# Optimization experiments

Hardware: AMD Instinct MI355X
Metric: run time of the kernel (lower is better)

Reference implementation:

```python
"""Hybrid streaming-encoder residual block (chunk-causal, CHUNK=64 frames).

Inputs: x (BATCH, SEQ, D_MODEL) float32, p (DEPTH, BATCH, SEQ, 256) float32 per-layer
embeddings, plus per-layer parameters stacked on a leading DEPTH axis.
Output: (BATCH, SEQ, D_MODEL).

Per layer:
  h = RMSNorm(x); one combined projection h @ W_in -> columns for
    [conv-branch x | B | C | GLA q | k | v | output gate | forget-gate low-rank | merge gate A | merge gate B]
  branch A: short gated conv  yA = W_Aout(B * causal_dwconv3(C * xin))
  branch B: gated linear attention (GLA), chunked, chunk-causal
  mix = sigmoid(gA) * yA + sigmoid(gB) * yB ; x += RMSNorm(mix @ W_o)
  x += RMSNorm(SwiGLU(RMSNorm(x)))
  x += RMSNorm(sigmoid(RMSNorm(x) @ W_pg) * (p[i] @ W_pp))
"""
import jax, jax.numpy as jnp
from jax import lax
import numpy as np

D_MODEL = 2048
BATCH = 4
SEQ = 2048
DEPTH = 1

CHUNK = 64
PLE_DIM = 256
EPS = 1e-6

MIX_A = D_MODEL // 2
CONV_WIDTH = 3

MIX_B = D_MODEL // 2
GLA_HEADS = 4
GLA_DK_TOTAL = MIX_B // 2
GLA_DK = GLA_DK_TOTAL // GLA_HEADS
GLA_DV = MIX_B // GLA_HEADS
GLA_GATE_RANK = 16
GLA_TAU = 16.0

D_FF = ((8 * D_MODEL // 3 + 255) // 256) * 256

IN_SPLITS = (MIX_A, MIX_A, MIX_A,
             GLA_DK_TOTAL, GLA_DK_TOTAL, MIX_B, MIX_B, GLA_GATE_RANK,
             D_MODEL, D_MODEL)
IN_COLS = sum(IN_SPLITS)


def rms_norm(x, gain):
    xf = x.astype(jnp.float32)
    y = xf * lax.rsqrt(jnp.mean(xf * xf, axis=-1, keepdims=True) + EPS)
    return (y * gain.astype(jnp.float32)).astype(x.dtype)


def short_conv_branch(u_x, u_b, u_c, conv_w, w_out):
    u = u_c * u_x
    y = lax.conv_general_dilated(
        u, conv_w[:, None, :].astype(u.dtype), window_strides=(1,),
        padding=[(CONV_WIDTH - 1, 0)],
        dimension_numbers=('NWC', 'WIO', 'NWC'),
        feature_group_count=MIX_A)
    return (u_b * y) @ w_out


def gla_branch(q, k, v, og, a_lr, w_alpha_up, b_alpha_up, head_gain, w_out):
    out_dtype = v.dtype
    bsz, seq = q.shape[0], q.shape[1]
    n = seq // CHUNK
    f32 = jnp.float32
    z = a_lr.astype(f32) @ w_alpha_up.astype(f32) + b_alpha_up.astype(f32)
    log_a = jax.nn.log_sigmoid(z) / GLA_TAU
    shp_k = (bsz, n, CHUNK, GLA_HEADS, GLA_DK)
    q = q.astype(f32).reshape(shp_k) * (GLA_DK ** -0.5)
    k = k.astype(f32).reshape(shp_k)
    v = v.astype(f32).reshape(bsz, n, CHUNK, GLA_HEADS, GLA_DV)
    b = jnp.cumsum(log_a.reshape(shp_k), axis=2)
    b_last = b[:, :, -1:]
    mid = b[:, :, CHUNK // 2:CHUNK // 2 + 1]
    a_fwd = jnp.einsum('bnthd,bnshd->bnhts', q * jnp.exp(b - mid), k * jnp.exp(mid - b))
    a_rev = jnp.einsum('bnthd,bnshd->bnhts', q * jnp.exp(mid - b), k * jnp.exp(b - mid))
    lower = jnp.tril(jnp.ones((CHUNK, CHUNK), dtype=bool))
    att = jnp.where(lower, a_fwd, a_rev)
    o_intra = jnp.einsum('bnhts,bnshv->bnthv', att, v)
    u_c = jnp.einsum('bnshd,bnshv->bnhdv', k * jnp.exp(b_last - b), v)
    decay = jnp.exp(b_last[:, :, 0])

    def step(state, inp):
        dec, upd = inp
        return dec[..., None] * state + upd, state

    s0 = jnp.zeros((bsz, GLA_HEADS, GLA_DK, GLA_DV), f32)
    _, s_in = lax.scan(step, s0, (jnp.moveaxis(decay, 1, 0), jnp.moveaxis(u_c, 1, 0)))
    s_in = jnp.moveaxis(s_in, 0, 1)
    o_inter = jnp.einsum('bnthd,bnhdv->bnthv', q * jnp.exp(b), s_in)
    o = (o_intra + o_inter).reshape(bsz, seq, GLA_HEADS, GLA_DV)
    o = o * lax.rsqrt(jnp.mean(o * o, axis=-1, keepdims=True) + EPS) * head_gain.astype(f32)
    o = o.reshape(bsz, seq, MIX_B) * jax.nn.silu(og.astype(f32))
    return o.astype(out_dtype) @ w_out


def setup_inputs(seed: int = 0) -> dict:
    key = jax.random.key(seed)
    ks = jax.random.split(key, 24)
    f32 = jnp.float32

    def nrm(k, shape, scale):
        return jax.random.normal(k, shape, f32) * scale

    def gain(k, dim):
        return 1.0 + 0.05 * jax.random.normal(k, (DEPTH, dim), f32)

    return {
        "x": nrm(ks[0], (BATCH, SEQ, D_MODEL), 1.0),
        "p": nrm(ks[1], (DEPTH, BATCH, SEQ, PLE_DIM), 1.0),
        "w_in": nrm(ks[2], (DEPTH, D_MODEL, IN_COLS), D_MODEL ** -0.5),
        "conv_w": nrm(ks[3], (DEPTH, CONV_WIDTH, MIX_A), CONV_WIDTH ** -0.5),
        "w_a_out": nrm(ks[4], (DEPTH, MIX_A, D_MODEL), MIX_A ** -0.5),
        "w_alpha_up": nrm(ks[5], (DEPTH, GLA_GATE_RANK, GLA_DK_TOTAL), GLA_GATE_RANK ** -0.5),
        "b_alpha_up": nrm(ks[6], (DEPTH, GLA_DK_TOTAL), 0.1),
        "gla_head_gain": gain(ks[7], GLA_DV),
        "w_b_out": nrm(ks[8], (DEPTH, MIX_B, D_MODEL), MIX_B ** -0.5),
        "w_mix_out": nrm(ks[9], (DEPTH, D_MODEL, D_MODEL), D_MODEL ** -0.5),
        "g_pre_mix": gain(ks[10], D_MODEL),
        "g_post_mix": gain(ks[11], D_MODEL),
        "g_pre_ffn": gain(ks[12], D_MODEL),
        "g_post_ffn": gain(ks[13], D_MODEL),
        "w_ff_gate": nrm(ks[14], (DEPTH, D_MODEL, D_FF), D_MODEL ** -0.5),
        "w_ff_up": nrm(ks[15], (DEPTH, D_MODEL, D_FF), D_MODEL ** -0.5),
        "w_ff_down": nrm(ks[16], (DEPTH, D_FF, D_MODEL), D_FF ** -0.5),
        "g_pre_ple": gain(ks[17], D_MODEL),
        "g_post_ple": gain(ks[18], D_MODEL),
        "w_ple_gate": nrm(ks[19], (DEPTH, D_MODEL, D_MODEL), D_MODEL ** -0.5),
        "w_ple_proj": nrm(ks[20], (DEPTH, PLE_DIM, D_MODEL), PLE_DIM ** -0.5),
    }


def reference(x, p, w_in, conv_w, w_a_out, w_alpha_up, b_alpha_up, gla_head_gain,
              w_b_out, w_mix_out, g_pre_mix, g_post_mix, g_pre_ffn, g_post_ffn,
              w_ff_gate, w_ff_up, w_ff_down, g_pre_ple, g_post_ple,
              w_ple_gate, w_ple_proj):
    split_idx = [int(c) for c in np.cumsum(IN_SPLITS)[:-1]]
    for i in range(DEPTH):
        h = rms_norm(x, g_pre_mix[i])
        proj = h @ w_in[i]
        (a_x, a_b, a_c, q, k, v, og, a_lr, gate_a, gate_b) = jnp.split(proj, split_idx, axis=-1)
        y_a = short_conv_branch(a_x, a_b, a_c, conv_w[i], w_a_out[i])
        y_b = gla_branch(q, k, v, og, a_lr, w_alpha_up[i], b_alpha_up[i],
                         gla_head_gain[i], w_b_out[i])
        mix = jax.nn.sigmoid(gate_a) * y_a + jax.nn.sigmoid(gate_b) * y_b
        x = x + rms_norm(mix @ w_mix_out[i], g_post_mix[i])
        h = rms_norm(x, g_pre_ffn[i])
        f = (jax.nn.silu(h @ w_ff_gate[i]) * (h @ w_ff_up[i])) @ w_ff_down[i]
        x = x + rms_norm(f, g_post_ffn[i])
        h = rms_norm(x, g_pre_ple[i])
        e = jax.nn.sigmoid(h @ w_ple_gate[i]) * (p[i] @ w_ple_proj[i])
        x = x + rms_norm(e, g_post_ple[i])
    return x
```

## Files before the change

kernel.hip:

```cpp
#include <hip/hip_runtime.h>
#include <hip/hip_cooperative_groups.h>
#include <cstdio>
namespace cg = cooperative_groups;

#define LAS __attribute__((address_space(3)))
typedef unsigned short bf16_t;
typedef short bf16x8 __attribute__((ext_vector_type(8)));
typedef float f32x4 __attribute__((ext_vector_type(4)));
typedef unsigned u32x4 __attribute__((ext_vector_type(4)));
typedef unsigned u32x2 __attribute__((ext_vector_type(2)));

constexpr int M_ = 8192, D_ = 2048, SEQ_ = 2048, NPROJ = 10240, FF_ = 5632, NFF1 = 11264, WIN_LD = 10256;
constexpr int C_AX = 0, C_AB = 1024, C_AC = 2048, C_Q = 3072, C_K = 3584, C_V = 4096, C_OG = 5120, C_GA = 6144, C_GB = 8192;
constexpr float EPS_ = 1e-6f;
constexpr int LDS_BYTES = 131072;

constexpr size_t WS_WIN = 0;
constexpr size_t WS_WAO = WS_WIN + (size_t)NPROJ * 2048 * 2;
constexpr size_t WS_WBO = WS_WAO + (size_t)2048 * 1024 * 2;
constexpr size_t WS_WMIX = WS_WBO + (size_t)2048 * 1024 * 2;
constexpr size_t WS_WFF1 = WS_WMIX + (size_t)2048 * 2048 * 2;
constexpr size_t WS_WDN = WS_WFF1 + (size_t)NFF1 * 2048 * 2;
constexpr size_t WS_WPG = WS_WDN + (size_t)2048 * FF_ * 2;
constexpr size_t WS_WPP = WS_WPG + (size_t)2048 * 2048 * 2;
constexpr size_t WS_H = WS_WPP + (size_t)2048 * 256 * 2;
constexpr size_t WS_PROJ = WS_H + (size_t)M_ * 2048 * 2;
constexpr size_t WS_ALR = WS_PROJ + (size_t)M_ * NPROJ * 2;
constexpr size_t WS_DEC = WS_ALR + (size_t)M_ * 16 * 4;
constexpr size_t WS_PART = WS_DEC + (size_t)512 * 128 * 4;
constexpr size_t WS_PBF = WS_PART + (size_t)M_ * 32 * 4;
constexpr size_t WS_END = WS_PBF + (size_t)M_ * 256 * 2;
constexpr size_t WS_T = WS_PROJ;
constexpr size_t WS_GU = WS_PROJ + (size_t)64 * 1024 * 1024;

__device__ __forceinline__ unsigned pk2(float lo, float hi) { unsigned r; asm("v_cvt_pk_bf16_f32 %0, %1, %2" : "=v"(r) : "v"(lo), "v"(hi)); return r; }
__device__ __forceinline__ float bflo(unsigned w) { return __uint_as_float(w << 16); }
__device__ __forceinline__ float bfhi(unsigned w) { return __uint_as_float(w & 0xffff0000u); }
__device__ __forceinline__ float bf2f(bf16_t b) { return __uint_as_float(((unsigned)b) << 16); }
__device__ __forceinline__ float sigmoidf_(float x) { return __builtin_amdgcn_rcpf(1.0f + __expf(-x)); }
__device__ __forceinline__ float wave_sum(float v) {
#pragma unroll
    for (int o = 1; o < 64; o <<= 1) v += __shfl_xor(v, o);
    return v;
}
__device__ __forceinline__ float dot4(f32x4 a, f32x4 b) { return (a.x * b.x + a.y * b.y) + (a.z * b.z + a.w * b.w); }
__device__ __forceinline__ void unpack8(u32x4 w, float (&f)[8]) {
    f[0] = bflo(w.x); f[1] = bfhi(w.x); f[2] = bflo(w.y); f[3] = bfhi(w.y); f[4] = bflo(w.z); f[5] = bfhi(w.z); f[6] = bflo(w.w); f[7] = bfhi(w.w);
}
__device__ __forceinline__ bf16x8 pack8(const float (&f)[8]) {
    u32x4 w; w.x = pk2(f[0], f[1]); w.y = pk2(f[2], f[3]); w.z = pk2(f[4], f[5]); w.w = pk2(f[6], f[7]);
    return __builtin_bit_cast(bf16x8, w);
}
#define LDS_WAIT() asm volatile("s_waitcnt lgkmcnt(0)" ::: "memory")

namespace pg8 {
constexpr int BM = 256, BK = 64, HALF = 128, HTB = HALF * BK * 2, NXCD = 8, WGM = 8;
__device__ __forceinline__ int lds_byte(int r, int c) { const int st = (r >> 4) * 2 + (c >> 5), rr = r & 15, cc = c & 31, ob = rr * 64 + cc * 2; return st * 1024 + (ob ^ (((ob >> 9) & 1) << 5)); }
__device__ __forceinline__ void stage_rc(int b, int& R, int& C) { const int st = b / 1024, sb = b % 1024, swz = sb ^ (((sb >> 9) & 1) << 5); R = (st >> 1) * 16 + swz / 64; C = (st & 1) * 32 + (swz % 64) / 2; }
__device__ __forceinline__ int perm32(int rho) { const int n = rho >> 4, i = rho & 15; return 8 * (i >> 2) + 4 * n + (i & 3); }

struct Unit { int pm, pn; };
struct Gemm { const bf16_t* A; const bf16_t* Bt; int lda, ldb, M, N, K; };

struct StaticOrder {
    int nM, nN, nwg, G, c;
    __device__ void init(int M, int N, int G_, int c_) { nM = M / BM; nN = N / BM; nwg = nM * nN; G = G_; c = c_; }
    __device__ bool next(int i, Unit& u) const {
        const long L = (long)i * G + c; if (L >= nwg) return false;
        int wgid = (int)L; { const int q = nwg / NXCD, r = nwg % NXCD, xcd = wgid % NXCD, off = wgid / NXCD; wgid = (xcd < r ? xcd * (q + 1) : r * (q + 1) + (xcd - r) * q) + off; }
        const int nig = WGM * nN, gid = wgid / nig, fm = gid * WGM, gsz = (nM - fm) < WGM ? (nM - fm) : WGM;
        u.pm = fm + ((wgid % nig) % gsz); u.pn = (wgid % nig) / gsz; return true;
    }
};

template <class Epi>
__device__ __forceinline__ void gemm_phase(LAS unsigned char* lds, const Gemm g, const StaticOrder& S, const Epi& E) {
    const int tid = threadIdx.x, wid = __builtin_amdgcn_readfirstlane(tid >> 6), lane = tid & 63, wr = wid >> 2, wc = wid & 3, fr = lane & 15, fq = lane >> 4;
    const int K = g.K, nt = K / BK;
    unsigned voffA[2], voffB[2];
#pragma unroll
    for (int i = 0; i < 2; ++i) { int R, C; stage_rc(tid * 16 + i * 8192, R, C); const int Rb = Epi::PERM ? ((R & ~31) + perm32(R & 31)) : R;
        voffA[i] = (unsigned)(R * g.lda + C) * 2u; voffB[i] = (unsigned)(Rb * g.ldb + C) * 2u; }
    const size_t kstep = (size_t)(BK * 2);
    const size_t hstepA = (size_t)HALF * g.lda * 2, hstepB = (size_t)HALF * g.ldb * 2;
    const size_t tstepA = 2 * hstepA, tstepB = 2 * hstepB;
    const unsigned ldsw = (unsigned)wid * 1024u;
    const int aoff = lds_byte(wr * 64 + fr, fq * 8), boff = lds_byte(wc * 32 + fr, fq * 8);
#define PG8_SA(b, h) (((b) * 2 + (h)) * HTB)
#define PG8_SB(b, h) ((4 + (b) * 2 + (h)) * HTB)
#define PG8_STAGE(bufoff, gbase, voff) do { _Pragma("unroll") for (int _i = 0; _i < 2; ++_i) \
        __builtin_amdgcn_global_load_lds((const unsigned*)((const char*)(gbase) + (voff)[_i]), (LAS unsigned*)(lds + (bufoff) + ldsw + _i * 8192), 16, 0, 0); } while (0)
#define PG8_LDA(dst, b, h) do { _Pragma("unroll") for (int m = 0; m < 4; ++m) _Pragma("unroll") for (int k = 0; k < 2; ++k) dst[m][k] = *(const LAS bf16x8*)(lds + PG8_SA(b, h) + aoff + m * 2048 + k * 1024); } while (0)
#define PG8_LDB(dst, b, h) do { _Pragma("unroll") for (int n = 0; n < 2; ++n) _Pragma("unroll") for (int k = 0; k < 2; ++k) dst[n][k] = *(const LAS bf16x8*)(lds + PG8_SB(b, h) + boff + n * 2048 + k * 1024); } while (0)
#define PG8_MMA(ai, bj, At, Bt) do { __builtin_amdgcn_s_setprio(1); _Pragma("unroll") for (int m = 0; m < 4; ++m) _Pragma("unroll") for (int n = 0; n < 2; ++n) _Pragma("unroll") for (int k = 0; k < 2; ++k) \
        acc[ai][bj][m][n] = __builtin_amdgcn_mfma_f32_16x16x32_bf16(Bt[n][k], At[m][k], acc[ai][bj][m][n], 0, 0, 0); __builtin_amdgcn_s_setprio(0); } while (0)
#define PG8_WAIT_V(n) asm volatile("s_waitcnt vmcnt(" #n ")" ::: "memory")
#define PG8_WAIT_L(n) asm volatile("s_waitcnt lgkmcnt(" #n ")" ::: "memory")
#define PG8_BAR __builtin_amdgcn_s_barrier()
#define PG8_SCHED __builtin_amdgcn_sched_barrier(0)
    Unit cur, nxt; int ui = 0;
    if (!S.next(0, cur)) return;
    f32x4 acc[2][2][4][2];
#pragma unroll
    for (int a = 0; a < 2; ++a)
#pragma unroll
        for (int b = 0; b < 2; ++b)
#pragma unroll
            for (int m = 0; m < 4; ++m)
#pragma unroll
                for (int n = 0; n < 2; ++n) acc[a][b][m][n] = (f32x4){0.f, 0.f, 0.f, 0.f};
    bf16x8 At[4][2], B0[2][2], B1[2][2];
    const char* cA = (const char*)g.A + (size_t)cur.pm * tstepA; const char* cB = (const char*)g.Bt + (size_t)cur.pn * tstepB;
    PG8_STAGE(PG8_SB(0, 0), cB, voffB); PG8_STAGE(PG8_SA(0, 0), cA, voffA); PG8_STAGE(PG8_SB(0, 1), cB + hstepB, voffB); PG8_STAGE(PG8_SA(0, 1), cA + hstepA, voffA);
    if (wr == 1) PG8_BAR;
    PG8_WAIT_V(4); PG8_BAR;
    PG8_STAGE(PG8_SB(1, 0), cB + kstep, voffB); PG8_STAGE(PG8_SA(1, 0), cA + kstep, voffA); PG8_STAGE(PG8_SB(1, 1), cB + hstepB + kstep, voffB);
    PG8_WAIT_V(6); PG8_BAR;
    for (;;) {
        const bool has_next = S.next(ui + 1, nxt);
        const char* nA = has_next ? (const char*)g.A + (size_t)nxt.pm * tstepA : cA; const char* nB = has_next ? (const char*)g.Bt + (size_t)nxt.pn * tstepB : cB;
        for (int t = 0; t < nt; t += 2) {
            const bool last = (t == nt - 2);
            const char* a1 = cA + (size_t)(t + 1) * kstep;
            const char* a2 = last ? nA : cA + (size_t)(t + 2) * kstep; const char* b2 = last ? nB : cB + (size_t)(t + 2) * kstep;
            const char* a3 = a2 + kstep; const char* b3 = b2 + kstep;
            PG8_LDB(B0, 0, 0); PG8_SCHED; PG8_LDA(At, 0, 0); PG8_STAGE(PG8_SA(1, 1), a1 + hstepA, voffA);
            PG8_WAIT_L(8); PG8_BAR; PG8_WAIT_L(0); PG8_MMA(0, 0, At, B0); PG8_BAR; PG8_SCHED;
            PG8_LDB(B1, 0, 1); PG8_STAGE(PG8_SB(0, 0), b2, voffB);
            PG8_BAR; PG8_WAIT_L(0); PG8_MMA(0, 1, At, B1); PG8_BAR;
            PG8_LDA(At, 0, 1); PG8_STAGE(PG8_SA(0, 0), a2, voffA);
            PG8_BAR; PG8_WAIT_L(0); PG8_MMA(1, 0, At, B0); PG8_BAR; PG8_SCHED;
            PG8_STAGE(PG8_SB(0, 1), b2 + hstepB, voffB);
            PG8_WAIT_V(6); PG8_BAR; PG8_MMA(1, 1, At, B1); PG8_BAR;
            PG8_LDB(B0, 1, 0); PG8_SCHED; PG8_LDA(At, 1, 0); PG8_STAGE(PG8_SA(0, 1), a2 + hstepA, voffA);
            PG8_WAIT_L(8); PG8_BAR; PG8_WAIT_L(0); PG8_MMA(0, 0, At, B0); PG8_BAR; PG8_SCHED;
            PG8_LDB(B1, 1, 1); PG8_STAGE(PG8_SB(1, 0), b3, voffB);
            PG8_BAR; PG8_WAIT_L(0); PG8_MMA(0, 1, At, B1); PG8_BAR;
            PG8_LDA(At, 1, 1); PG8_STAGE(PG8_SA(1, 0), a3, voffA);
            PG8_BAR; PG8_WAIT_L(0); PG8_MMA(1, 0, At, B0); PG8_BAR; PG8_SCHED;
            PG8_STAGE(PG8_SB(1, 1), b3 + hstepB, voffB);
            PG8_WAIT_V(6); PG8_BAR; PG8_MMA(1, 1, At, B1); PG8_BAR;
        }
        E(acc, cur.pm, cur.pn, wr, wc, fr, fq);
        if (!has_next) break;
#pragma unroll
        for (int a = 0; a < 2; ++a)
#pragma unroll
            for (int b = 0; b < 2; ++b)
#pragma unroll
                for (int m = 0; m < 4; ++m)
#pragma unroll
                    for (int n = 0; n < 2; ++n) acc[a][b][m][n] = (f32x4){0.f, 0.f, 0.f, 0.f};
        cur = nxt; cA = nA; cB = nB; ++ui;
    }
    PG8_WAIT_V(0);
    if (wr == 0) PG8_BAR;
    PG8_BAR;
#undef PG8_SA
#undef PG8_SB
#undef PG8_STAGE
#undef PG8_LDA
#undef PG8_LDB
#undef PG8_MMA
#undef PG8_WAIT_V
#undef PG8_WAIT_L
#undef PG8_BAR
#undef PG8_SCHED
}
}

enum { EP_BF16 = 0, EP_GATE = 1, EP_GATEADD = 2, EP_F32PART = 3, EP_SWIGLU = 4, EP_F32 = 5, EP_SIGMUL = 6 };
template <int MODE> struct Epi {
    static constexpr bool PERM = (MODE == EP_BF16 || MODE == EP_GATE || MODE == EP_GATEADD || MODE == EP_SWIGLU);
    void* out; int ldo;
    const void* aux; int ldaux;
    float* tmp;
    float* part;
    __device__ __forceinline__ void operator()(const f32x4 (&acc)[2][2][4][2], int pm, int pn, int wr, int wc, int fr, int fq) const {
        const int row0 = pm * 256 + wr * 64 + fr;
        const int cl = 32 * wc + (PERM ? 8 * fq : 4 * fq);
#pragma unroll
        for (int ai = 0; ai < 2; ++ai)
#pragma unroll
        for (int m = 0; m < 4; ++m) {
            const size_t r = (size_t)(row0 + ai * 128 + m * 16);
            if constexpr (MODE == EP_SWIGLU) {
                u32x4 w; unsigned ww[4];
#pragma unroll
                for (int n = 0; n < 2; ++n) { const f32x4 g = acc[ai][0][m][n], u = acc[ai][1][m][n]; float v[4];
#pragma unroll
                    for (int j = 0; j < 4; ++j) v[j] = g[j] * sigmoidf_(g[j]) * u[j];
                    ww[2 * n] = pk2(v[0], v[1]); ww[2 * n + 1] = pk2(v[2], v[3]); }
                w.x = ww[0]; w.y = ww[1]; w.z = ww[2]; w.w = ww[3];
                *(u32x4*)((bf16_t*)out + r * ldo + pn * 128 + cl) = w;
            } else {
                float ss = 0.f;
#pragma unroll
                for (int bj = 0; bj < 2; ++bj) {
                    const int c = pn * 256 + bj * 128 + cl;
                    if constexpr (MODE == EP_BF16) {
                        const f32x4 a0 = acc[ai][bj][m][0], a1 = acc[ai][bj][m][1]; u32x4 w;
                        w.x = pk2(a0[0], a0[1]); w.y = pk2(a0[2], a0[3]); w.z = pk2(a1[0], a1[1]); w.w = pk2(a1[2], a1[3]);
                        *(u32x4*)((bf16_t*)out + r * ldo + c) = w;
                    } else if constexpr (MODE == EP_GATE || MODE == EP_GATEADD) {
                        const u32x4 gw = *(const u32x4*)((const bf16_t*)aux + r * ldaux + c); float gt[8]; unpack8(gw, gt);
                        f32x4 v0, v1; const f32x4 a0 = acc[ai][bj][m][0], a1 = acc[ai][bj][m][1];
#pragma unroll
                        for (int j = 0; j < 4; ++j) { v0[j] = a0[j] * sigmoidf_(gt[j]); v1[j] = a1[j] * sigmoidf_(gt[4 + j]); }
                        float* tp = tmp + r * 2048 + c;
                        if constexpr (MODE == EP_GATE) { *(f32x4*)tp = v0; *(f32x4*)(tp + 4) = v1; }
                        else { const f32x4 t0 = *(const f32x4*)tp, t1 = *(const f32x4*)(tp + 4); v0 += t0; v1 += t1; u32x4 w;
                            w.x = pk2(v0[0], v0[1]); w.y = pk2(v0[2], v0[3]); w.z = pk2(v1[0], v1[1]); w.w = pk2(v1[2], v1[3]);
                            *(u32x4*)((bf16_t*)out + r * ldo + c) = w; }
                    } else {
#pragma unroll
                        for (int n = 0; n < 2; ++n) { f32x4 a = acc[ai][bj][m][n]; float* op = (float*)out + r * ldo + c + 16 * n;
                            if constexpr (MODE == EP_SIGMUL) { const f32x4 t = *(const f32x4*)((const float*)aux + r * ldaux + c + 16 * n);
#pragma unroll
                                for (int j = 0; j < 4; ++j) a[j] = sigmoidf_(a[j]) * t[j]; }
                            *(f32x4*)op = a;
                            if constexpr (MODE != EP_F32) ss += dot4(a, a); }
                    }
                }
                if constexpr (MODE == EP_F32PART || MODE == EP_SIGMUL) {
                    ss += __shfl_xor(ss, 16); ss += __shfl_xor(ss, 32);
                    if (fq == 0) part[r * 32 + pn * 4 + wc] = ss;
                }
            }
        }
    }
};

struct Params {
    const float *x, *p, *w_in, *conv_w, *w_a_out, *w_alpha_up, *b_alpha_up, *head_gain, *w_b_out, *w_mix_out,
                *g_pre_mix, *g_post_mix, *g_pre_ffn, *g_post_ffn, *w_ff_gate, *w_ff_up, *w_ff_down, *g_pre_ple, *g_post_ple, *w_ple_gate, *w_ple_proj;
    float* out; unsigned char* ws;
};

__device__ __forceinline__ void tr_item(const float* src, int ld_src, bf16_t* dst, int ldd, LAS float* scr, int lane) {
#pragma unroll 8
    for (int i = 0; i < 32; ++i) { const int kk = 2 * i + (lane >> 5); scr[kk * 33 + (lane & 31)] = src[(size_t)kk * ld_src + (lane & 31)]; }
    LDS_WAIT();
    const int c = lane & 7;
#pragma unroll
    for (int j = 0; j < 4; ++j) { const int n = (lane >> 3) + 8 * j; const LAS float* s = scr + (8 * c) * 33 + n;
        u32x4 o; o.x = pk2(s[0 * 33], s[1 * 33]); o.y = pk2(s[2 * 33], s[3 * 33]); o.z = pk2(s[4 * 33], s[5 * 33]); o.w = pk2(s[6 * 33], s[7 * 33]);
        *(u32x4*)(dst + (size_t)n * ldd + 8 * c) = o; }
    LDS_WAIT();
}

__device__ __forceinline__ void row_pass(const float* T, const float* part, const float* xin, float* xout, bf16_t* H, const float* gpost, const float* gpre, int m, int lane) {
    f32x4 v[8];
    const f32x4* xr = (const f32x4*)(xin + (size_t)m * D_) + lane;
    if (T) {
        float ps = lane < 32 ? part[(size_t)m * 32 + lane] : 0.f;
        const float rs = rsqrtf(wave_sum(ps) * (1.0f / D_) + EPS_);
        const f32x4* tr = (const f32x4*)(T + (size_t)m * D_) + lane; const f32x4* gp = (const f32x4*)gpost + lane;
#pragma unroll
        for (int j = 0; j < 8; ++j) { const f32x4 t = tr[64 * j], xv = xr[64 * j], g = gp[64 * j]; v[j] = xv + t * rs * g; }
    } else {
#pragma unroll
        for (int j = 0; j < 8; ++j) v[j] = xr[64 * j];
    }
    if (xout) { f32x4* xo = (f32x4*)(xout + (size_t)m * D_) + lane;
#pragma unroll
        for (int j = 0; j < 8; ++j) xo[64 * j] = v[j]; }
    if (H) {
        float s = 0.f;
#pragma unroll
        for (int j = 0; j < 8; ++j) s += dot4(v[j], v[j]);
        const float rs = rsqrtf(wave_sum(s) * (1.0f / D_) + EPS_);
        const f32x4* gq = (const f32x4*)gpre + lane; u32x2* ho = (u32x2*)(H + (size_t)m * D_) + lane;
#pragma unroll
        for (int j = 0; j < 8; ++j) { const f32x4 g = gq[64 * j]; const f32x4 h = v[j] * rs * g; u32x2 w; w.x = pk2(h[0], h[1]); w.y = pk2(h[2], h[3]); ho[64 * j] = w; }
    }
}

constexpr int GL_A = 0;
constexpr int GL_B = 4096;
constexpr int GL_V = GL_B + 64 * 132 * 4;
constexpr int GL_K = GL_V + 64 * 264 * 2;
constexpr int GL_RS = GL_K + 64 * 136 * 2;
static_assert(GL_RS + 2048 + 256 <= LDS_BYTES, "GLA LDS");

__device__ __forceinline__ void gla_bc(const float* ALR, const float* w_up, const float* b_up, int m0, int h, LAS float* sA, LAS float* sB, int tid) {
    if (tid < 256) { const f32x4 v = *(const f32x4*)(ALR + (size_t)m0 * 16 + tid * 4); *(LAS f32x4*)(sA + tid * 4) = v; }
    __syncthreads();
    const int d = tid & 127, seg = tid >> 7;
    float w[16];
#pragma unroll
    for (int r = 0; r < 16; ++r) w[r] = w_up[r * 512 + h * 128 + d];
    const float bias = b_up[h * 128 + d];
    float run = 0.f;
#pragma unroll 4
    for (int i = 0; i < 16; ++i) { const int t = seg * 16 + i; float z = bias;
#pragma unroll
        for (int r4 = 0; r4 < 4; ++r4) { const f32x4 a = *(const LAS f32x4*)(sA + t * 16 + r4 * 4); z += a.x * w[4 * r4] + a.y * w[4 * r4 + 1] + a.z * w[4 * r4 + 2] + a.w * w[4 * r4 + 3]; }
        const float ls = fminf(z, 0.f) - __logf(1.0f + __expf(-fabsf(z)));
        run += ls * (1.0f / 16.0f); sB[t * 132 + d] = run; }
    __syncthreads();
    float off = 0.f;
    for (int s = 0; s < seg; ++s) off += sB[(16 * s + 15) * 132 + d];
    __syncthreads();
    if (seg > 0) {
#pragma unroll 4
        for (int i = 0; i < 16; ++i) sB[(seg * 16 + i) * 132 + d] += off; }
    __syncthreads();
}

__global__ void __launch_bounds__(512, 2) mega_fwd(Params P) {
    extern __shared__ __attribute__((aligned(16))) unsigned char lds_raw[];
    LAS unsigned char* lds = (LAS unsigned char*)lds_raw;
    cg::grid_group grid = cg::this_grid();
    const int tid = threadIdx.x, lane = tid & 63, wave = __builtin_amdgcn_readfirstlane(tid >> 6);
    const int G = gridDim.x, bid = blockIdx.x;
    const int gw = bid * 8 + wave, NGW = G * 8;
    const int gtid = bid * 512 + tid, NT = G * 512;
    unsigned char* ws = P.ws;
    bf16_t* WT_in = (bf16_t*)(ws + WS_WIN); bf16_t* WT_ao = (bf16_t*)(ws + WS_WAO); bf16_t* WT_bo = (bf16_t*)(ws + WS_WBO); bf16_t* WT_mix = (bf16_t*)(ws + WS_WMIX);
    bf16_t* WT_ff1 = (bf16_t*)(ws + WS_WFF1); bf16_t* WT_dn = (bf16_t*)(ws + WS_WDN); bf16_t* WT_pg = (bf16_t*)(ws + WS_WPG); bf16_t* WT_pp = (bf16_t*)(ws + WS_WPP);
    bf16_t* Hb = (bf16_t*)(ws + WS_H); bf16_t* PROJ = (bf16_t*)(ws + WS_PROJ); float* ALR = (float*)(ws + WS_ALR); float* DEC = (float*)(ws + WS_DEC);
    float* PART = (float*)(ws + WS_PART); bf16_t* PBF = (bf16_t*)(ws + WS_PBF);
    bf16_t* MIX = (bf16_t*)(ws + WS_WIN); float* Tb = (float*)(ws + WS_T); bf16_t* GU = (bf16_t*)(ws + WS_GU); float* TMP2 = (float*)(ws + WS_GU);
    float* UT = P.out;
    float* TMP = P.out;

    {
        LAS float* scr = (LAS float*)(lds + wave * 8448);
        constexpr int I_IN = 32 * 320, I_AO = 16 * 64, I_MIX = 32 * 64, I_FF1 = 32 * 352, I_DN = 88 * 64, I_PG = 32 * 64, I_PP = 4 * 64;
        constexpr int NITEMS = I_IN + 2 * I_AO + I_MIX + I_FF1 + I_DN + I_PG + I_PP;
        for (int it = gw; it < NITEMS; it += NGW) {
            int r = it;
            if (r < I_IN) { const int kb = r / 320, nb = r % 320, n0 = 32 * nb, sc = n0 < 6144 ? n0 : n0 + 16;
                tr_item(P.w_in + (size_t)kb * 64 * WIN_LD + sc, WIN_LD, WT_in + (size_t)n0 * 2048 + kb * 64, 2048, scr, lane); continue; } r -= I_IN;
            if (r < I_AO) { const int kb = r / 64, nb = r % 64; tr_item(P.w_a_out + (size_t)kb * 64 * 2048 + 32 * nb, 2048, WT_ao + (size_t)32 * nb * 1024 + kb * 64, 1024, scr, lane); continue; } r -= I_AO;
            if (r < I_AO) { const int kb = r / 64, nb = r % 64; tr_item(P.w_b_out + (size_t)kb * 64 * 2048 + 32 * nb, 2048, WT_bo + (size_t)32 * nb * 1024 + kb * 64, 1024, scr, lane); continue; } r -= I_AO;
            if (r < I_MIX) { const int kb = r / 64, nb = r % 64; tr_item(P.w_mix_out + (size_t)kb * 64 * 2048 + 32 * nb, 2048, WT_mix + (size_t)32 * nb * 2048 + kb * 64, 2048, scr, lane); continue; } r -= I_MIX;
            if (r < I_FF1) { const int kb = r / 352, nb = r % 352, n0 = 32 * nb, pn = n0 >> 8, w = n0 & 255;
                const float* src = (w < 128 ? P.w_ff_gate : P.w_ff_up) + (size_t)kb * 64 * FF_ + 128 * pn + (w & 127);
                tr_item(src, FF_, WT_ff1 + (size_t)n0 * 2048 + kb * 64, 2048, scr, lane); continue; } r -= I_FF1;
            if (r < I_DN) { const int kb = r / 64, nb = r % 64; tr_item(P.w_ff_down + (size_t)kb * 64 * 2048 + 32 * nb, 2048, WT_dn + (size_t)32 * nb * FF_ + kb * 64, FF_, scr, lane); continue; } r -= I_DN;
            if (r < I_PG) { const int kb = r / 64, nb = r % 64; tr_item(P.w_ple_gate + (size_t)kb * 64 * 2048 + 32 * nb, 2048, WT_pg + (size_t)32 * nb * 2048 + kb * 64, 2048, scr, lane); continue; } r -= I_PG;
            { const int kb = r / 64, nb = r % 64; tr_item(P.w_ple_proj + (size_t)kb * 64 * 2048 + 32 * nb, 2048, WT_pp + (size_t)32 * nb * 256 + kb * 64, 256, scr, lane); }
        }
        for (int i = gtid; i < M_ * 256 / 8; i += NT) { const f32x4 a = *(const f32x4*)(P.p + (size_t)i * 8), b = *(const f32x4*)(P.p + (size_t)i * 8 + 4);
            u32x4 w; w.x = pk2(a[0], a[1]); w.y = pk2(a[2], a[3]); w.z = pk2(b[0], b[1]); w.w = pk2(b[2], b[3]); *(u32x4*)(PBF + (size_t)i * 8) = w; }
        __syncthreads();
        LAS float* sW = (LAS float*)lds;
        for (int i = 0; i < 16; ++i) { const int idx = tid + 512 * i, k = idx >> 2, r4 = idx & 3;
            const f32x4 v = *(const f32x4*)(P.w_in + (size_t)k * WIN_LD + 6144 + 4 * r4);
            sW[(4 * r4 + 0) * 2048 + k] = v.x; sW[(4 * r4 + 1) * 2048 + k] = v.y; sW[(4 * r4 + 2) * 2048 + k] = v.z; sW[(4 * r4 + 3) * 2048 + k] = v.w; }
        __syncthreads();
        for (int m = gw; m < M_; m += NGW) {
            const f32x4* xr = (const f32x4*)(P.x + (size_t)m * D_) + lane; const f32x4* gq = (const f32x4*)P.g_pre_mix + lane;
            f32x4 v[8]; float s = 0.f;
#pragma unroll
            for (int j = 0; j < 8; ++j) { v[j] = xr[64 * j]; s += dot4(v[j], v[j]); }
            const float rs = rsqrtf(wave_sum(s) * (1.0f / D_) + EPS_);
            u32x2* ho = (u32x2*)(Hb + (size_t)m * D_) + lane;
#pragma unroll
            for (int j = 0; j < 8; ++j) { const f32x4 g = gq[64 * j]; v[j] = v[j] * rs * g; u32x2 w; w.x = pk2(v[j][0], v[j][1]); w.y = pk2(v[j][2], v[j][3]); ho[64 * j] = w; }
            float mine = 0.f;
#pragma unroll
            for (int r = 0; r < 16; ++r) { float a = 0.f;
#pragma unroll
                for (int j = 0; j < 8; ++j) { const f32x4 wv = *(const LAS f32x4*)(sW + r * 2048 + 4 * lane + 256 * j); a += dot4(v[j], wv); }
                a = wave_sum(a); mine = (lane == r) ? a : mine; }
            if (lane < 16) ALR[(size_t)m * 16 + lane] = mine;
        }
    }
    grid.sync();

    {
        pg8::Gemm g{Hb, WT_in, 2048, 2048, M_, NPROJ, 2048}; pg8::StaticOrder S; S.init(M_, NPROJ, G, bid);
        Epi<EP_BF16> E{PROJ, NPROJ, nullptr, 0, nullptr, nullptr};
        pg8::gemm_phase(lds, g, S, E);
    }
    grid.sync();

    {
        bf16_t* AB = Hb;
        for (int idx = gtid; idx < M_ * 128; idx += NT) {
            const int m = idx >> 7, c = (idx & 127) * 8, t = m & (SEQ_ - 1);
            const bf16_t* pr = PROJ + (size_t)m * NPROJ;
            float u0[8], u1[8], u2[8], ab[8], tmpv[8];
            { u32x4 a = *(const u32x4*)(pr + C_AX + c), cc = *(const u32x4*)(pr + C_AC + c); unpack8(a, u0); unpack8(cc, tmpv);
#pragma unroll
              for (int i = 0; i < 8; ++i) u0[i] *= tmpv[i]; }
            if (t >= 1) { u32x4 a = *(const u32x4*)(pr - NPROJ + C_AX + c), cc = *(const u32x4*)(pr - NPROJ + C_AC + c); unpack8(a, u1); unpack8(cc, tmpv);
#pragma unroll
              for (int i = 0; i < 8; ++i) u1[i] *= tmpv[i]; }
            else {
#pragma unroll
              for (int i = 0; i < 8; ++i) u1[i] = 0.f; }
            if (t >= 2) { u32x4 a = *(const u32x4*)(pr - 2 * NPROJ + C_AX + c), cc = *(const u32x4*)(pr - 2 * NPROJ + C_AC + c); unpack8(a, u2); unpack8(cc, tmpv);
#pragma unroll
              for (int i = 0; i < 8; ++i) u2[i] *= tmpv[i]; }
            else {
#pragma unroll
              for (int i = 0; i < 8; ++i) u2[i] = 0.f; }
            { u32x4 b = *(const u32x4*)(pr + C_AB + c); unpack8(b, ab); }
            float y[8];
#pragma unroll
            for (int i4 = 0; i4 < 2; ++i4) { const f32x4 w0 = *(const f32x4*)(P.conv_w + c + 4 * i4), w1 = *(const f32x4*)(P.conv_w + 1024 + c + 4 * i4), w2 = *(const f32x4*)(P.conv_w + 2048 + c + 4 * i4);
#pragma unroll
                for (int j = 0; j < 4; ++j) { const int i = 4 * i4 + j; y[i] = ab[i] * (w0[j] * u2[i] + w1[j] * u1[i] + w2[j] * u0[i]); } }
            *(bf16x8*)(AB + (size_t)m * 2048 + c) = pack8(y);
        }
        LAS float* sA = (LAS float*)(lds + GL_A); LAS float* sB = (LAS float*)(lds + GL_B);
        LAS bf16_t* sV = (LAS bf16_t*)(lds + GL_V); LAS bf16_t* sK = (LAS bf16_t*)(lds + GL_K);
        const int fr = lane & 15, fq = lane >> 4;
        for (int item = bid; item < 512; item += G) {
            const int h = item & 3, bn = item >> 2, m0 = bn * 64;
            gla_bc(ALR, P.w_alpha_up, P.b_alpha_up, m0, h, sA, sB, tid);
#pragma unroll
            for (int it = 0; it < 2; ++it) { const int idx = tid + 512 * it, s = idx >> 4, g8 = (idx & 15) * 8;
                const u32x4 kw = *(const u32x4*)(PROJ + (size_t)(m0 + s) * NPROJ + C_K + h * 128 + g8); float kf[8]; unpack8(kw, kf);
#pragma unroll
                for (int i = 0; i < 8; ++i) kf[i] *= __expf(sB[63 * 132 + g8 + i] - sB[s * 132 + g8 + i]);
                *(LAS bf16x8*)(sK + s * 136 + g8) = pack8(kf); }
#pragma unroll
            for (int it = 0; it < 4; ++it) { const int idx = tid + 512 * it, s = idx >> 5, g8 = (idx & 31) * 8;
                *(LAS u32x4*)(sV + s * 264 + g8) = *(const u32x4*)(PROJ + (size_t)(m0 + s) * NPROJ + C_V + h * 256 + g8); }
            if (tid < 128) DEC[(size_t)item * 128 + tid] = __expf(sB[63 * 132 + tid]);
            __syncthreads();
            bf16x8 Bk[2];
#pragma unroll
            for (int ks = 0; ks < 2; ++ks) {
#pragma unroll
                for (int i = 0; i < 8; ++i) Bk[ks][i] = (short)sK[(ks * 32 + fq * 8 + i) * 136 + 16 * wave + fr]; }
            float* ut = UT + (size_t)item * 32768;
#pragma unroll 2
            for (int mt = 0; mt < 16; ++mt) {
                f32x4 acc = {0.f, 0.f, 0.f, 0.f};
#pragma unroll
                for (int ks = 0; ks < 2; ++ks) { bf16x8 Av;
#pragma unroll
                    for (int i = 0; i < 8; ++i) Av[i] = (short)sV[(ks * 32 + fq * 8 + i) * 264 + 16 * mt + fr];
                    acc = __builtin_amdgcn_mfma_f32_16x16x32_bf16(Av, Bk[ks], acc, 0, 0, 0); }
#pragma unroll
                for (int j = 0; j < 4; ++j) ut[(16 * mt + fq * 4 + j) * 128 + 16 * wave + fr] = acc[j];
            }
            __syncthreads();
        }
    }
    grid.sync();

    {
        for (int e = gtid; e < 16 * 32768; e += NT) {
            const int bh = e >> 15, rem = e & 32767, b = bh >> 2, h = bh & 3, d = rem & 127;
            float st = 0.f;
#pragma unroll 8
            for (int n = 0; n < 32; ++n) { const int item = (b * 32 + n) * 4 + h; float* p = UT + (size_t)item * 32768 + rem;
                const float u = *p, dec = DEC[item * 128 + d]; *p = st; st = dec * st + u; }
        }
    }
    grid.sync();

    {
        bf16_t* AB = Hb;
        LAS float* sA = (LAS float*)(lds + GL_A); LAS float* sB = (LAS float*)(lds + GL_B);
        LAS bf16_t* sV = (LAS bf16_t*)(lds + GL_V); LAS bf16_t* sT = (LAS bf16_t*)(lds + GL_K);
        LAS float* sRS = (LAS float*)(lds + GL_RS); LAS float* sR = (LAS float*)(lds + GL_RS + 2048);
        const int fr = lane & 15, fq = lane >> 4;
        const float scale = 0.08838834764831845f;
        for (int item = bid; item < 512; item += G) {
            const int h = item & 3, bn = item >> 2, m0 = bn * 64;
            gla_bc(ALR, P.w_alpha_up, P.b_alpha_up, m0, h, sA, sB, tid);
#pragma unroll
            for (int it = 0; it < 4; ++it) { const int idx = tid + 512 * it, s = idx >> 5, g8 = (idx & 31) * 8;
                *(LAS u32x4*)(sV + s * 264 + g8) = *(const u32x4*)(PROJ + (size_t)(m0 + s) * NPROJ + C_V + h * 256 + g8); }
            {
                const int tt = wave & 3, sp = wave >> 2;
                f32x4 af[2], ar[2];
#pragma unroll
                for (int i = 0; i < 2; ++i) { af[i] = (f32x4){0.f, 0.f, 0.f, 0.f}; ar[i] = (f32x4){0.f, 0.f, 0.f, 0.f}; }
#pragma unroll
                for (int kk = 0; kk < 4; ++kk) {
                    const int d0 = kk * 32 + fq * 8, t = 16 * tt + fr;
                    float mid[8], qf[8], qr[8];
                    { const f32x4 a = *(const LAS f32x4*)(sB + 32 * 132 + d0), b = *(const LAS f32x4*)(sB + 32 * 132 + d0 + 4);
                      mid[0] = a.x; mid[1] = a.y; mid[2] = a.z; mid[3] = a.w; mid[4] = b.x; mid[5] = b.y; mid[6] = b.z; mid[7] = b.w; }
                    { const u32x4 qw = *(const u32x4*)(PROJ + (size_t)(m0 + t) * NPROJ + C_Q + h * 128 + d0); float q[8]; unpack8(qw, q);
                      const f32x4 a = *(const LAS f32x4*)(sB + t * 132 + d0), b = *(const LAS f32x4*)(sB + t * 132 + d0 + 4);
                      const float bt[8] = {a.x, a.y, a.z, a.w, b.x, b.y, b.z, b.w};
#pragma unroll
                      for (int i = 0; i < 8; ++i) { const float qs = q[i] * scale; qf[i] = qs * __expf(bt[i] - mid[i]); qr[i] = qs * __expf(mid[i] - bt[i]); } }
                    const bf16x8 Af = pack8(qf), Ar = pack8(qr);
#pragma unroll
                    for (int s2 = 0; s2 < 2; ++s2) {
                        const int s = 16 * (2 * sp + s2) + fr; float kf[8], kr[8];
                        const u32x4 kw = *(const u32x4*)(PROJ + (size_t)(m0 + s) * NPROJ + C_K + h * 128 + d0); float k[8]; unpack8(kw, k);
                        const f32x4 a = *(const LAS f32x4*)(sB + s * 132 + d0), b = *(const LAS f32x4*)(sB + s * 132 + d0 + 4);
                        const float bs[8] = {a.x, a.y, a.z, a.w, b.x, b.y, b.z, b.w};
#pragma unroll
                        for (int i = 0; i < 8; ++i) { kf[i] = k[i] * __expf(mid[i] - bs[i]); kr[i] = k[i] * __expf(bs[i] - mid[i]); }
                        af[s2] = __builtin_amdgcn_mfma_f32_16x16x32_bf16(Af, pack8(kf), af[s2], 0, 0, 0);
                        ar[s2] = __builtin_amdgcn_mfma_f32_16x16x32_bf16(Ar, pack8(kr), ar[s2], 0, 0, 0);
                    }
                }
#pragma unroll
                for (int s2 = 0; s2 < 2; ++s2)
#pragma unroll
                    for (int j = 0; j < 4; ++j) { const int t = 16 * tt + fq * 4 + j, s = 16 * (2 * sp + s2) + fr;
                        const float v = (s <= t) ? af[s2][j] : ar[s2][j];
                        sT[t * 72 + s] = (bf16_t)(pk2(v, 0.f) & 0xffffu); }
            }
            __syncthreads();
            f32x4 o[4][2];
#pragma unroll
            for (int a = 0; a < 4; ++a)
#pragma unroll
                for (int b = 0; b < 2; ++b) o[a][b] = (f32x4){0.f, 0.f, 0.f, 0.f};
#pragma unroll
            for (int ks = 0; ks < 2; ++ks) {
                bf16x8 Bv[2];
#pragma unroll
                for (int v2 = 0; v2 < 2; ++v2)
#pragma unroll
                    for (int i = 0; i < 8; ++i) Bv[v2][i] = (short)sV[(ks * 32 + fq * 8 + i) * 264 + 16 * (2 * wave + v2) + fr];
#pragma unroll
                for (int tt = 0; tt < 4; ++tt) { const bf16x8 Aa = *(const LAS bf16x8*)(sT + (16 * tt + fr) * 72 + ks * 32 + fq * 8);
#pragma unroll
                    for (int v2 = 0; v2 < 2; ++v2) o[tt][v2] = __builtin_amdgcn_mfma_f32_16x16x32_bf16(Aa, Bv[v2], o[tt][v2], 0, 0, 0); }
            }
            const float* ut = UT + (size_t)item * 32768;
#pragma unroll
            for (int kk = 0; kk < 4; ++kk) {
                const int d0 = kk * 32 + fq * 8;
                bf16x8 Bs[2];
#pragma unroll
                for (int v2 = 0; v2 < 2; ++v2) { const float* sp = ut + (16 * (2 * wave + v2) + fr) * 128 + d0; const f32x4 a = *(const f32x4*)sp, b = *(const f32x4*)(sp + 4);
                    const float f[8] = {a.x, a.y, a.z, a.w, b.x, b.y, b.z, b.w}; Bs[v2] = pack8(f); }
#pragma unroll
                for (int tt = 0; tt < 4; ++tt) { const int t = 16 * tt + fr;
                    const u32x4 qw = *(const u32x4*)(PROJ + (size_t)(m0 + t) * NPROJ + C_Q + h * 128 + d0); float q[8]; unpack8(qw, q);
                    const f32x4 a = *(const LAS f32x4*)(sB + t * 132 + d0), b = *(const LAS f32x4*)(sB + t * 132 + d0 + 4);
                    const float bt[8] = {a.x, a.y, a.z, a.w, b.x, b.y, b.z, b.w};
#pragma unroll
                    for (int i = 0; i < 8; ++i) q[i] = q[i] * scale * __expf(bt[i]);
                    const bf16x8 Aq = pack8(q);
#pragma unroll
                    for (int v2 = 0; v2 < 2; ++v2) o[tt][v2] = __builtin_amdgcn_mfma_f32_16x16x32_bf16(Aq, Bs[v2], o[tt][v2], 0, 0, 0); }
            }
#pragma unroll
            for (int tt = 0; tt < 4; ++tt)
#pragma unroll
                for (int j = 0; j < 4; ++j) { float p = o[tt][0][j] * o[tt][0][j] + o[tt][1][j] * o[tt][1][j];
                    p += __shfl_xor(p, 1); p += __shfl_xor(p, 2); p += __shfl_xor(p, 4); p += __shfl_xor(p, 8);
                    if (fr == 0) sRS[wave * 64 + 16 * tt + fq * 4 + j] = p; }
            __syncthreads();
            if (tid < 64) { float s = 0.f;
#pragma unroll
                for (int w = 0; w < 8; ++w) s += sRS[w * 64 + tid];
                sR[tid] = rsqrtf(s * (1.0f / 256.0f) + EPS_); }
            __syncthreads();
#pragma unroll
            for (int tt = 0; tt < 4; ++tt)
#pragma unroll
                for (int j = 0; j < 4; ++j) { const int t = 16 * tt + fq * 4 + j; const float rs = sR[t];
#pragma unroll
                    for (int v2 = 0; v2 < 2; ++v2) { const int vc = 16 * (2 * wave + v2) + fr;
                        const float og = bf2f(PROJ[(size_t)(m0 + t) * NPROJ + C_OG + h * 256 + vc]);
                        const float val = o[tt][v2][j] * rs * P.head_gain[vc] * og * sigmoidf_(og);
                        AB[(size_t)(m0 + t) * 2048 + 1024 + h * 256 + vc] = (bf16_t)(pk2(val, 0.f) & 0xffffu); } }
            __syncthreads();
        }
    }
    grid.sync();

    {
        pg8::StaticOrder S; S.init(M_, 2048, G, bid);
        { pg8::Gemm g{Hb, WT_ao, 2048, 1024, M_, 2048, 1024}; Epi<EP_GATE> E{nullptr, 0, PROJ + C_GA, NPROJ, TMP, nullptr}; pg8::gemm_phase(lds, g, S, E); }
        { pg8::Gemm g{Hb + 1024, WT_bo, 2048, 1024, M_, 2048, 1024}; Epi<EP_GATEADD> E{MIX, 2048, PROJ + C_GB, NPROJ, TMP, nullptr}; pg8::gemm_phase(lds, g, S, E); }
    }
    grid.sync();

    {
        pg8::Gemm g{MIX, WT_mix, 2048, 2048, M_, 2048, 2048}; pg8::StaticOrder S; S.init(M_, 2048, G, bid);
        Epi<EP_F32PART> E{Tb, 2048, nullptr, 0, nullptr, PART};
        pg8::gemm_phase(lds, g, S, E);
    }
    grid.sync();

    for (int m = gw; m < M_; m += NGW) row_pass(Tb, PART, P.x, P.out, Hb, P.g_post_mix, P.g_pre_ffn, m, lane);
    grid.sync();

    {
        pg8::Gemm g{Hb, WT_ff1, 2048, 2048, M_, NFF1, 2048}; pg8::StaticOrder S; S.init(M_, NFF1, G, bid);
        Epi<EP_SWIGLU> E{GU, FF_, nullptr, 0, nullptr, nullptr};
        pg8::gemm_phase(lds, g, S, E);
    }
    grid.sync();

    {
        pg8::Gemm g{GU, WT_dn, FF_, FF_, M_, 2048, FF_}; pg8::StaticOrder S; S.init(M_, 2048, G, bid);
        Epi<EP_F32PART> E{Tb, 2048, nullptr, 0, nullptr, PART};
        pg8::gemm_phase(lds, g, S, E);
    }
    grid.sync();

    for (int m = gw; m < M_; m += NGW) row_pass(Tb, PART, P.out, P.out, Hb, P.g_post_ffn, P.g_pre_ple, m, lane);
    grid.sync();

    {
        pg8::StaticOrder S; S.init(M_, 2048, G, bid);
        { pg8::Gemm g{PBF, WT_pp, 256, 256, M_, 2048, 256}; Epi<EP_F32> E{TMP2, 2048, nullptr, 0, nullptr, nullptr}; pg8::gemm_phase(lds, g, S, E); }
        { pg8::Gemm g{Hb, WT_pg, 2048, 2048, M_, 2048, 2048}; Epi<EP_SIGMUL> E{Tb, 2048, TMP2, 2048, nullptr, PART}; pg8::gemm_phase(lds, g, S, E); }
    }
    grid.sync();

    for (int m = gw; m < M_; m += NGW) row_pass(Tb, PART, P.out, P.out, nullptr, P.g_post_ple, nullptr, m, lane);
}

extern "C" void kernel_launch(void* const* d_in, const int* in_sizes, int n_in, void* d_out, int out_size, void* d_ws, size_t ws_size, hipStream_t stream) {
    static int grid_blocks = 0;
    if (grid_blocks == 0) {
        if (n_in != 21 || out_size != M_ * D_ || ws_size < WS_END) { fprintf(stderr, "kernel_launch: unexpected shapes (n_in %d, out %d, ws %zu, need %zu)\n", n_in, out_size, ws_size, (size_t)WS_END); grid_blocks = -1; return; }
        int dev = 0, cus = 0, per_cu = 0;
        (void)hipGetDevice(&dev);
        (void)hipDeviceGetAttribute(&cus, hipDeviceAttributeMultiprocessorCount, dev);
        if (hipFuncSetAttribute((const void*)mega_fwd, hipFuncAttributeMaxDynamicSharedMemorySize, LDS_BYTES) != hipSuccess) { fprintf(stderr, "kernel_launch: hipFuncSetAttribute failed\n"); grid_blocks = -1; return; }
        if (hipOccupancyMaxActiveBlocksPerMultiprocessor(&per_cu, (const void*)mega_fwd, 512, LDS_BYTES) != hipSuccess || per_cu < 1) { fprintf(stderr, "kernel_launch: occupancy query says %d\n", per_cu); grid_blocks = -1; return; }
        grid_blocks = cus;
    }
    if (grid_blocks < 0) return;
    Params p{};
    const float** pp = (const float**)&p;
    for (int i = 0; i < 21; ++i) pp[i] = (const float*)d_in[i];
    p.out = (float*)d_out; p.ws = (unsigned char*)d_ws;
    void* args[] = {&p};
    hipError_t e = hipLaunchCooperativeKernel((const void*)mega_fwd, dim3(grid_blocks), dim3(512), args, LDS_BYTES, stream);
    if (e != hipSuccess) fprintf(stderr, "cooperative launch failed: %s (grid %d)\n", hipGetErrorString(e), grid_blocks);
}
```

Baseline: 1.674 ms.

## Replace cooperative grid.sync with hierarchical per-XCD atomic barrier

Swaps most grid-wide cooperative-groups syncs for a custom two-level barrier. Blocks first arrive on a per-XCD counter, then one leader per XCD arrives on a top-level counter, cutting contention on a single global atomic. The barrier state lives in a zeroed workspace region (reset by a memset each launch) plus a small LDS cache, and spin-waits include a timeout escape. This adds a memset launch and risks correctness if the XCC id grouping or the memory fences are wrong; the grid.sync after the weight-transpose phase is left unchanged.

```diff
diff --git a/kernel.hip b/kernel.hip
--- a/kernel.hip
+++ b/kernel.hip
@@ -13,7 +13,7 @@
 constexpr int M_ = 8192, D_ = 2048, SEQ_ = 2048, NPROJ = 10240, FF_ = 5632, NFF1 = 11264, WIN_LD = 10256;
 constexpr int C_AX = 0, C_AB = 1024, C_AC = 2048, C_Q = 3072, C_K = 3584, C_V = 4096, C_OG = 5120, C_GA = 6144, C_GB = 8192;
 constexpr float EPS_ = 1e-6f;
-constexpr int LDS_BYTES = 131072;
+constexpr int LDS_BYTES = 131072 + 256;
 
 constexpr size_t WS_WIN = 0;
 constexpr size_t WS_WAO = WS_WIN + (size_t)NPROJ * 2048 * 2;
@@ -29,7 +29,9 @@
 constexpr size_t WS_DEC = WS_ALR + (size_t)M_ * 16 * 4;
 constexpr size_t WS_PART = WS_DEC + (size_t)512 * 128 * 4;
 constexpr size_t WS_PBF = WS_PART + (size_t)M_ * 32 * 4;
-constexpr size_t WS_END = WS_PBF + (size_t)M_ * 256 * 2;
+constexpr size_t WS_BAR = WS_PBF + (size_t)M_ * 256 * 2;
+constexpr size_t WS_BAR_BYTES = 16384;
+constexpr size_t WS_END = WS_BAR + WS_BAR_BYTES;
 constexpr size_t WS_T = WS_PROJ;
 constexpr size_t WS_GU = WS_PROJ + (size_t)64 * 1024 * 1024;
 
@@ -52,6 +54,68 @@
     return __builtin_bit_cast(bf16x8, w);
 }
 #define LDS_WAIT() asm volatile("s_waitcnt lgkmcnt(0)" ::: "memory")
+
+
+#define XB_TMO      128
+#define XB_XCNT(j)  (256  + 64 * (j))
+#define XB_XSUB(j)  (1280 + 64 * (j))
+#define XB_XGEN(j)  (2304 + 64 * (j))
+#define XB_TOP      3328
+#define XB_TOPGEN   3392
+#define XCD_BAR_WORDS 3456
+#define XB_SPIN_CAP (1u << 18)
+__device__ __forceinline__ unsigned xb_ld(unsigned* p)              { return __hip_atomic_load(p, __ATOMIC_RELAXED, __HIP_MEMORY_SCOPE_AGENT); }
+__device__ __forceinline__ unsigned xb_add(unsigned* p, unsigned v) { return __hip_atomic_fetch_add(p, v, __ATOMIC_RELAXED, __HIP_MEMORY_SCOPE_AGENT); }
+__device__ __forceinline__ unsigned xb_xcc_id() { return (unsigned)__builtin_amdgcn_s_getreg((3 << 11) | 20) & 0xFu; }
+#define XB_SPIN(cond, bar) do { unsigned _sp = 0; while (cond) { __builtin_amdgcn_s_sleep(1); \
+    if ((++_sp & 255u) == 0u) { if (xb_ld(&(bar)[XB_TMO])) break; if (_sp > XB_SPIN_CAP) { atomicAdd(&(bar)[XB_TMO], 1u); break; } } } } while (0)
+struct XcdBarrier { unsigned* bar; unsigned x; volatile LAS unsigned* st; };
+__device__ __forceinline__ XcdBarrier xcd_barrier_post(unsigned* bar, volatile LAS unsigned* st) {
+    XcdBarrier b; b.bar = bar; b.x = xb_xcc_id(); b.st = st;
+    if (threadIdx.x == 0) (void)xb_add(&bar[XB_XCNT(b.x)], 1u);
+    return b;
+}
+__device__ __forceinline__ void xcd_barrier_complete(unsigned* bar, unsigned x, unsigned& nloc, unsigned& nx) {
+    const unsigned G = gridDim.x * gridDim.y * gridDim.z;
+    unsigned sum, cnt, mine, sp = 0u;
+    for (;;) {
+        sum = 0u; cnt = 0u; mine = 0u;
+#pragma unroll
+        for (unsigned j = 0; j < 16; ++j) { const unsigned c = xb_ld(&bar[XB_XCNT(j)]); sum += c; cnt += (c > 0u) ? 1u : 0u; mine = (j == x) ? c : mine; }
+        if (sum == G) break;
+        __builtin_amdgcn_s_sleep(1);
+        if ((++sp & 255u) == 0u) { if (xb_ld(&bar[XB_TMO])) break; if (sp > XB_SPIN_CAP) { atomicAdd(&bar[XB_TMO], 1u); break; } }
+    }
+    nloc = mine > 0u ? mine : 1u; nx = cnt > 0u ? cnt : 1u;
+}
+__device__ __forceinline__ void xcd_barrier(const XcdBarrier& b) {
+    asm volatile("s_waitcnt vmcnt(0)" ::: "memory");
+    __syncthreads();
+    if (threadIdx.x == 0) {
+        unsigned* bar = b.bar;
+        __builtin_amdgcn_s_waitcnt(0);
+        unsigned nloc = b.st[0], nx = b.st[1];
+        if (nloc == 0u) { xcd_barrier_complete(bar, b.x, nloc, nx); b.st[0] = nloc; b.st[1] = nx; }
+        const unsigned old = xb_add(&bar[XB_XSUB(b.x)], 1u);
+        const unsigned gen = old / nloc;
+        if (old + 1u == (gen + 1u) * nloc) {
+            __builtin_amdgcn_fence(__ATOMIC_RELEASE, "agent");
+            asm volatile("s_waitcnt vmcnt(0)" ::: "memory");
+            const unsigned og = xb_add(&bar[XB_TOP], 1u);
+            const unsigned tg = og / nx;
+            if (og + 1u == (tg + 1u) * nx) xb_add(&bar[XB_TOPGEN], 1u);
+            else XB_SPIN(xb_ld(&bar[XB_TOPGEN]) == tg, bar);
+            __builtin_amdgcn_fence(__ATOMIC_ACQUIRE, "agent");
+            xb_add(&bar[XB_XGEN(b.x)], 1u);
+            asm volatile("s_waitcnt vmcnt(0)" ::: "memory");
+        } else {
+            XB_SPIN(xb_ld(&bar[XB_XGEN(b.x)]) == gen, bar);
+            __builtin_amdgcn_fence(__ATOMIC_ACQUIRE, "agent");
+            asm volatile("s_waitcnt vmcnt(0)" ::: "memory");
+        }
+    }
+    __syncthreads();
+}
 
 namespace pg8 {
 constexpr int BM = 256, BK = 64, HALF = 128, HTB = HALF * BK * 2, NXCD = 8, WGM = 8;
@@ -317,6 +381,10 @@
     const int gw = bid * 8 + wave, NGW = G * 8;
     const int gtid = bid * 512 + tid, NT = G * 512;
     unsigned char* ws = P.ws;
+    volatile LAS unsigned* xst = (volatile LAS unsigned*)(lds + 131072);
+    if (tid < 2) xst[tid] = 0u;
+    __syncthreads();
+    const XcdBarrier xbar = xcd_barrier_post((unsigned*)(ws + WS_BAR), xst);
     bf16_t* WT_in = (bf16_t*)(ws + WS_WIN); bf16_t* WT_ao = (bf16_t*)(ws + WS_WAO); bf16_t* WT_bo = (bf16_t*)(ws + WS_WBO); bf16_t* WT_mix = (bf16_t*)(ws + WS_WMIX);
     bf16_t* WT_ff1 = (bf16_t*)(ws + WS_WFF1); bf16_t* WT_dn = (bf16_t*)(ws + WS_WDN); bf16_t* WT_pg = (bf16_t*)(ws + WS_WPG); bf16_t* WT_pp = (bf16_t*)(ws + WS_WPP);
     bf16_t* Hb = (bf16_t*)(ws + WS_H); bf16_t* PROJ = (bf16_t*)(ws + WS_PROJ); float* ALR = (float*)(ws + WS_ALR); float* DEC = (float*)(ws + WS_DEC);
@@ -376,7 +444,7 @@
         Epi<EP_BF16> E{PROJ, NPROJ, nullptr, 0, nullptr, nullptr};
         pg8::gemm_phase(lds, g, S, E);
     }
-    grid.sync();
+    xcd_barrier(xbar);
 
     {
         bf16_t* AB = Hb;
@@ -444,7 +512,7 @@
             __syncthreads();
         }
     }
-    grid.sync();
+    xcd_barrier(xbar);
 
     {
         for (int e = gtid; e < 16 * 32768; e += NT) {
@@ -455,7 +523,7 @@
                 const float u = *p, dec = DEC[item * 128 + d]; *p = st; st = dec * st + u; }
         }
     }
-    grid.sync();
+    xcd_barrier(xbar);
 
     {
         bf16_t* AB = Hb;
@@ -567,48 +635,48 @@
             __syncthreads();
         }
     }
-    grid.sync();
+    xcd_barrier(xbar);
 
     {
         pg8::StaticOrder S; S.init(M_, 2048, G, bid);
         { pg8::Gemm g{Hb, WT_ao, 2048, 1024, M_, 2048, 1024}; Epi<EP_GATE> E{nullptr, 0, PROJ + C_GA, NPROJ, TMP, nullptr}; pg8::gemm_phase(lds, g, S, E); }
         { pg8::Gemm g{Hb + 1024, WT_bo, 2048, 1024, M_, 2048, 1024}; Epi<EP_GATEADD> E{MIX, 2048, PROJ + C_GB, NPROJ, TMP, nullptr}; pg8::gemm_phase(lds, g, S, E); }
     }
-    grid.sync();
+    xcd_barrier(xbar);
 
     {
         pg8::Gemm g{MIX, WT_mix, 2048, 2048, M_, 2048, 2048}; pg8::StaticOrder S; S.init(M_, 2048, G, bid);
         Epi<EP_F32PART> E{Tb, 2048, nullptr, 0, nullptr, PART};
         pg8::gemm_phase(lds, g, S, E);
     }
-    grid.sync();
+    xcd_barrier(xbar);
 
     for (int m = gw; m < M_; m += NGW) row_pass(Tb, PART, P.x, P.out, Hb, P.g_post_mix, P.g_pre_ffn, m, lane);
-    grid.sync();
+    xcd_barrier(xbar);
 
     {
         pg8::Gemm g{Hb, WT_ff1, 2048, 2048, M_, NFF1, 2048}; pg8::StaticOrder S; S.init(M_, NFF1, G, bid);
         Epi<EP_SWIGLU> E{GU, FF_, nullptr, 0, nullptr, nullptr};
         pg8::gemm_phase(lds, g, S, E);
     }
-    grid.sync();
+    xcd_barrier(xbar);
 
     {
         pg8::Gemm g{GU, WT_dn, FF_, FF_, M_, 2048, FF_}; pg8::StaticOrder S; S.init(M_, 2048, G, bid);
         Epi<EP_F32PART> E{Tb, 2048, nullptr, 0, nullptr, PART};
         pg8::gemm_phase(lds, g, S, E);
     }
-    grid.sync();
+    xcd_barrier(xbar);
 
     for (int m = gw; m < M_; m += NGW) row_pass(Tb, PART, P.out, P.out, Hb, P.g_post_ffn, P.g_pre_ple, m, lane);
-    grid.sync();
+    xcd_barrier(xbar);
 
     {
         pg8::StaticOrder S; S.init(M_, 2048, G, bid);
         { pg8::Gemm g{PBF, WT_pp, 256, 256, M_, 2048, 256}; Epi<EP_F32> E{TMP2, 2048, nullptr, 0, nullptr, nullptr}; pg8::gemm_phase(lds, g, S, E); }
         { pg8::Gemm g{Hb, WT_pg, 2048, 2048, M_, 2048, 2048}; Epi<EP_SIGMUL> E{Tb, 2048, TMP2, 2048, nullptr, PART}; pg8::gemm_phase(lds, g, S, E); }
     }
-    grid.sync();
+    xcd_barrier(xbar);
 
     for (int m = gw; m < M_; m += NGW) row_pass(Tb, PART, P.out, P.out, nullptr, P.g_post_ple, nullptr, m, lane);
 }
@@ -629,6 +697,7 @@
     const float** pp = (const float**)&p;
     for (int i = 0; i < 21; ++i) pp[i] = (const float*)d_in[i];
     p.out = (float*)d_out; p.ws = (unsigned char*)d_ws;
+    if (hipMemsetAsync((char*)d_ws + WS_BAR, 0, WS_BAR_BYTES, stream) != hipSuccess) { fprintf(stderr, "kernel_launch: memset failed\n"); return; }
     void* args[] = {&p};
     hipError_t e = hipLaunchCooperativeKernel((const void*)mega_fwd, dim3(grid_blocks), dim3(512), args, LDS_BYTES, stream);
     if (e != hipSuccess) fprintf(stderr, "cooperative launch failed: %s (grid %d)\n", hipGetErrorString(e), grid_blocks);
```

Result: faster. 1.418 ms (-15.3%).
